# Kernel optimization log

Measured on AMD Instinct MI355X. Metric: run time of the kernel, lower is better.

Reference implementation:

```python
import jax
import jax.numpy as jnp
from jax import lax
import numpy as np

D_MODEL = 1024
BATCH = 2
SEQ = 8192
DEPTH = 4

GRID_W = 64
CTX_LEN = 256
EPS = 1e-6

POOL_WIDTH = 512
POOL_WINDOWS = (2, 4, 8, 16)
POOL_GROUP = POOL_WIDTH // len(POOL_WINDOWS)

HY_WIDTH = 512
HY_EMB = 33
HY_BANDS = (HY_EMB - 1) // 2
HY_FILTER_HIDDEN = 64

MLA_HEADS = 8
QK_NOPE = 64
QK_ROPE = 32
QK_DIM = QK_NOPE + QK_ROPE
V_HEAD = 64
Q_LORA = 384
KV_LORA = 256
MLA_SCALE = QK_DIM ** -0.5
ROPE_BASE = 10000.0
Q_BLOCK = 128

D_FF = 4 * D_MODEL
N_BRANCH = 3
N_MOD = 6

OFF_POOL = 0
OFF_HY = OFF_POOL + POOL_WIDTH
OFF_Q = OFF_HY + 3 * HY_WIDTH
OFF_KV = OFF_Q + Q_LORA
OFF_GATE = OFF_KV + KV_LORA + QK_ROPE
D_IN = OFF_GATE + N_BRANCH * D_MODEL


def rmsnorm(x, g):
    xf = x.astype(jnp.float32)
    y = xf * lax.rsqrt(jnp.mean(xf * xf, axis=-1, keepdims=True) + EPS)
    return (y * g.astype(jnp.float32)).astype(x.dtype)


def axial_rope_tables(n_rows):
    f32 = jnp.float32
    rows = jnp.repeat(jnp.arange(n_rows, dtype=f32), GRID_W)
    cols = jnp.tile(jnp.arange(GRID_W, dtype=f32), n_rows)
    half = QK_ROPE // 2
    inv = ROPE_BASE ** (-jnp.arange(0, half, 2, dtype=f32) / half)
    ar = rows[:, None] * inv
    ac = cols[:, None] * inv
    ang = jnp.concatenate([ar, ar, ac, ac], axis=-1)
    return jnp.cos(ang), jnp.sin(ang)


def apply_axial_rope(x, cos, sin):
    q = QK_ROPE // 4
    rot = jnp.concatenate([-x[..., q:2 * q], x[..., :q], -x[..., 3 * q:], x[..., 2 * q:3 * q]], axis=-1)
    return x * cos.astype(x.dtype) + rot * sin.astype(x.dtype)


def pool_mixer(p, w_group, scale):
    f32 = jnp.float32
    b_, L, _ = p.shape
    pf = p.astype(f32)
    cs = jnp.concatenate([jnp.zeros((b_, 1, POOL_WIDTH), f32), jnp.cumsum(pf, axis=1)], axis=1)
    t = jnp.arange(L)
    outs = []
    for gi, w in enumerate(POOL_WINDOWS):
        lo = jnp.clip(t - w // 2, 0, L)
        hi = jnp.clip(t + w // 2, 0, L)
        sl = slice(gi * POOL_GROUP, (gi + 1) * POOL_GROUP)
        csg = cs[:, :, sl]
        mean = (jnp.take(csg, hi, axis=1) - jnp.take(csg, lo, axis=1)) / (hi - lo).astype(f32)[None, :, None]
        outs.append(mean - pf[:, :, sl])
    u = jnp.stack(outs, axis=2).astype(p.dtype)
    u = jnp.einsum('blgc,gcd->blgd', u, w_group).reshape(b_, L, POOL_WIDTH)
    return u * scale


def short_conv(u, w, b):
    up = jnp.pad(u, ((0, 0), (1, 1), (0, 0)))
    return up[:, :-2] * w[0] + up[:, 1:-1] * w[1] + up[:, 2:] * w[2] + b


def hyena_filter(L, w1, b1, freq1, w2, b2, freq2, w3, decay):
    f32 = jnp.float32
    t = jnp.linspace(0.0, 1.0, L, dtype=f32)[:, None]
    omega = 2.0 * np.pi * jnp.arange(L, dtype=f32)[:, None] / L
    bands = jnp.linspace(1e-4, HY_BANDS - 1, HY_BANDS, dtype=f32)[None, :]
    z = jnp.concatenate([t, jnp.cos(omega * bands), -jnp.sin(omega * bands)], axis=-1)
    hid = jnp.sin(freq1.astype(f32) * (z @ w1.astype(f32) + b1.astype(f32)))
    hid = jnp.sin(freq2.astype(f32) * (hid @ w2.astype(f32) + b2.astype(f32)))
    h = (hid @ w3.astype(f32)).reshape(L, 2, HY_WIDTH)
    h = h * jnp.exp(-t[:, :, None] * jnp.abs(decay.astype(f32)))
    h_fwd, h_bwd = h[:, 0], h[1:, 1]
    l1 = jnp.sum(jnp.abs(h_fwd), axis=0) + jnp.sum(jnp.abs(h_bwd), axis=0)
    filt = jnp.concatenate([h_fwd, jnp.zeros((1, HY_WIDTH), f32), h_bwd[::-1]], axis=0)
    return filt / l1


def long_conv(u, filt):
    L = u.shape[1]
    u_f = jnp.fft.rfft(u.astype(jnp.float32), n=2 * L, axis=1)
    f_f = jnp.fft.rfft(filt, n=2 * L, axis=0)
    y = jnp.fft.irfft(u_f * f_f[None], n=2 * L, axis=1)[:, :L]
    return y.astype(u.dtype)


def hyena_mixer(u, lp):
    L = u.shape[1]
    x0, x1, v = jnp.split(short_conv(u, lp['hy_conv_w'], lp['hy_conv_b']), 3, axis=-1)
    filt = hyena_filter(L, lp['hy_f_w1'], lp['hy_f_b1'], lp['hy_f_freq1'], lp['hy_f_w2'],
                        lp['hy_f_b2'], lp['hy_f_freq2'], lp['hy_f_w3'], lp['hy_decay'])
    zv = v * x1
    return x0 * (long_conv(zv, filt) + zv * lp['hy_bias'])


def mla_query(c_q, q_norm_g, w_uq, cos, sin):
    b_, L, _ = c_q.shape
    q = (rmsnorm(c_q, q_norm_g) @ w_uq).reshape(b_, L, MLA_HEADS, QK_DIM)
    if cos is None:
        return q
    q_pe = apply_axial_rope(q[..., QK_NOPE:], cos[None, :, None, :], sin[None, :, None, :])
    return jnp.concatenate([q[..., :QK_NOPE], q_pe], axis=-1)


def mla_kv(c_kv, kv_norm_g, w_ukv, cos, sin):
    b_, L, _ = c_kv.shape
    kv = (rmsnorm(c_kv[..., :KV_LORA], kv_norm_g) @ w_ukv).reshape(b_, L, MLA_HEADS, QK_NOPE + V_HEAD)
    k_nope, v = kv[..., :QK_NOPE], kv[..., QK_NOPE:]
    k_pe = c_kv[..., KV_LORA:]
    if cos is not None:
        k_pe = apply_axial_rope(k_pe, cos[None], sin[None])
    k_pe = jnp.broadcast_to(k_pe[:, :, None, :], (b_, L, MLA_HEADS, QK_ROPE))
    return jnp.concatenate([k_nope, k_pe], axis=-1), v


def attend(q, k, v):
    s = jnp.einsum('bqhd,bkhd->bhqk', q, k).astype(jnp.float32) * MLA_SCALE
    p = jax.nn.softmax(s, axis=-1).astype(v.dtype)
    return jnp.einsum('bhqk,bkhd->bqhd', p, v)


def blocked_attend(q, k, v):
    b_, L, H, dk = q.shape
    qb = q.reshape(b_, L // Q_BLOCK, Q_BLOCK, H, dk).transpose(1, 0, 2, 3, 4)
    ob = lax.map(lambda qi: attend(qi, k, v), qb)
    return ob.transpose(1, 0, 2, 3, 4).reshape(b_, L, H, V_HEAD)


def token_mix(proj, k_ctx, v_ctx, lp, cos, sin):
    b_, L, _ = proj.shape
    ga, gb, gc = jnp.split(jax.nn.sigmoid(proj[..., OFF_GATE:]), N_BRANCH, axis=-1)
    a = pool_mixer(proj[..., OFF_POOL:OFF_HY], lp['pool_w'], lp['pool_scale']) @ lp['pool_out']
    b = hyena_mixer(proj[..., OFF_HY:OFF_Q], lp) @ lp['hy_out']
    q = mla_query(proj[..., OFF_Q:OFF_KV], lp['q_norm_g'], lp['w_uq'], cos, sin)
    if cos is None:
        o = attend(q, k_ctx, v_ctx)
    else:
        k_lat, v_lat = mla_kv(proj[..., OFF_KV:OFF_GATE], lp['kv_norm_g'], lp['w_ukv'], cos, sin)
        o = blocked_attend(q, jnp.concatenate([k_ctx, k_lat], axis=1), jnp.concatenate([v_ctx, v_lat], axis=1))
    cm = o.reshape(b_, L, MLA_HEADS * V_HEAD) @ lp['w_o']
    return (ga * a + gb * b + gc * cm) @ lp['w_out']


def sq_relu_mlp(x, w1, w2):
    return jnp.square(jax.nn.relu(x @ w1)) @ w2


def setup_inputs(seed: int = 0) -> dict:
    key = jax.random.key(seed)
    ks = iter(jax.random.split(key, 40))
    f32 = jnp.float32

    def nrm(shape, s):
        return jax.random.normal(next(ks), shape, f32) * s

    def gain(shape):
        return 1.0 + nrm(shape, 0.02)

    L_ = DEPTH
    return {
        'x': nrm((BATCH, SEQ, D_MODEL), 1.0),
        'c': nrm((BATCH, D_MODEL), 1.0),
        'ctx': nrm((BATCH, CTX_LEN, D_MODEL), 1.0),
        'c_ctx': nrm((D_MODEL,), 1.0),
        'w_mod': nrm((L_, D_MODEL, N_MOD * D_MODEL), 0.5 * D_MODEL ** -0.5),
        'b_mod': nrm((L_, N_MOD * D_MODEL), 0.02),
        'norm1_g': gain((L_, D_MODEL)),
        'norm2_g': gain((L_, D_MODEL)),
        'w_in': nrm((L_, D_MODEL, D_IN), D_MODEL ** -0.5),
        'pool_w': nrm((L_, len(POOL_WINDOWS), POOL_GROUP, POOL_GROUP), POOL_GROUP ** -0.5),
        'pool_scale': 1.0 + nrm((L_, POOL_WIDTH), 0.1),
        'pool_out': nrm((L_, POOL_WIDTH, D_MODEL), POOL_WIDTH ** -0.5),
        'hy_conv_w': nrm((L_, 3, 3 * HY_WIDTH), 3 ** -0.5),
        'hy_conv_b': nrm((L_, 3 * HY_WIDTH), 0.02),
        'hy_f_w1': nrm((L_, HY_EMB, HY_FILTER_HIDDEN), HY_EMB ** -0.5),
        'hy_f_b1': nrm((L_, HY_FILTER_HIDDEN), 0.1),
        'hy_f_freq1': 1.0 + nrm((L_, HY_FILTER_HIDDEN), 0.1),
        'hy_f_w2': nrm((L_, HY_FILTER_HIDDEN, HY_FILTER_HIDDEN), HY_FILTER_HIDDEN ** -0.5),
        'hy_f_b2': nrm((L_, HY_FILTER_HIDDEN), 0.1),
        'hy_f_freq2': 1.0 + nrm((L_, HY_FILTER_HIDDEN), 0.1),
        'hy_f_w3': nrm((L_, HY_FILTER_HIDDEN, 2 * HY_WIDTH), HY_FILTER_HIDDEN ** -0.5),
        'hy_decay': jax.random.uniform(next(ks), (L_, 2, HY_WIDTH), f32, 3.0, 15.0),
        'hy_bias': nrm((L_, HY_WIDTH), 0.5),
        'hy_out': nrm((L_, HY_WIDTH, D_MODEL), HY_WIDTH ** -0.5),
        'q_norm_g': gain((L_, Q_LORA)),
        'w_uq': nrm((L_, Q_LORA, MLA_HEADS * QK_DIM), Q_LORA ** -0.5),
        'kv_norm_g': gain((L_, KV_LORA)),
        'w_ukv': nrm((L_, KV_LORA, MLA_HEADS * (QK_NOPE + V_HEAD)), KV_LORA ** -0.5),
        'w_o': nrm((L_, MLA_HEADS * V_HEAD, D_MODEL), (MLA_HEADS * V_HEAD) ** -0.5),
        'w_out': nrm((L_, D_MODEL, D_MODEL), D_MODEL ** -0.5),
        'w_ff1': nrm((L_, D_MODEL, D_FF), D_MODEL ** -0.5),
        'w_ff2': nrm((L_, D_FF, D_MODEL), D_FF ** -0.5),
        'final_g': gain((D_MODEL,)),
    }


def reference(x, c, ctx, c_ctx, w_mod, b_mod, norm1_g, norm2_g, w_in, pool_w, pool_scale, pool_out,
              hy_conv_w, hy_conv_b, hy_f_w1, hy_f_b1, hy_f_freq1, hy_f_w2, hy_f_b2, hy_f_freq2, hy_f_w3,
              hy_decay, hy_bias, hy_out, q_norm_g, w_uq, kv_norm_g, w_ukv, w_o, w_out, w_ff1, w_ff2,
              final_g):
    ROWS = x.shape[1] // GRID_W
    cos, sin = axial_rope_tables(ROWS)
    s_lat = jax.nn.silu(c)
    s_ctx = jax.nn.silu(c_ctx)
    h, hc = x, ctx
    for l in range(DEPTH):
        lp = {
            'pool_w': pool_w[l], 'pool_scale': pool_scale[l], 'pool_out': pool_out[l],
            'hy_conv_w': hy_conv_w[l], 'hy_conv_b': hy_conv_b[l],
            'hy_f_w1': hy_f_w1[l], 'hy_f_b1': hy_f_b1[l], 'hy_f_freq1': hy_f_freq1[l],
            'hy_f_w2': hy_f_w2[l], 'hy_f_b2': hy_f_b2[l], 'hy_f_freq2': hy_f_freq2[l],
            'hy_f_w3': hy_f_w3[l], 'hy_decay': hy_decay[l], 'hy_bias': hy_bias[l], 'hy_out': hy_out[l],
            'q_norm_g': q_norm_g[l], 'w_uq': w_uq[l], 'kv_norm_g': kv_norm_g[l], 'w_ukv': w_ukv[l],
            'w_o': w_o[l], 'w_out': w_out[l],
        }
        last = l == DEPTH - 1
        sh1, sc1, g1, sh2, sc2, g2 = jnp.split((s_lat @ w_mod[l] + b_mod[l])[:, None, :], N_MOD, axis=-1)
        mod_c = s_ctx @ w_mod[l] + b_mod[l]
        sh1c, sc1c = mod_c[:D_MODEL], mod_c[D_MODEL:2 * D_MODEL]
        xn = rmsnorm(h, norm1_g[l]) * (1 + sc1) + sh1
        xnc = rmsnorm(hc, norm1_g[l]) * (1 + sc1c) + sh1c
        if last:
            proj_c = None
            ckv_c = xnc @ w_in[l][:, OFF_KV:OFF_GATE]
# ... rest of the reference not shown
```

## Files before the change

kernel.hip:

```cpp
#include <hip/hip_runtime.h>
#include <hip/hip_cooperative_groups.h>
#include <cstdio>
namespace cg = cooperative_groups;

typedef unsigned short u16;
using bf16x8 = __attribute__((ext_vector_type(8))) short;
using f32x4 = __attribute__((ext_vector_type(4))) float;
using f32x16 = __attribute__((ext_vector_type(16))) float;

constexpr int D = 1024, SEQ = 8192, CTX = 256, SP = 8448, MROWS = 16896, NMT = 66;
constexpr int DIN = 5792, DINP = 5888, DFF = 4096;
constexpr int OFF_HY = 512, OFF_Q = 2048, OFF_KV = 2432, OFF_GATE = 2720;
constexpr int NT = 512;
constexpr float EPS = 1e-6f;

constexpr size_t WS_H = 0;
constexpr size_t WS_PROJ = WS_H + (size_t)MROWS * D * 4;
constexpr size_t WS_U = WS_PROJ + (size_t)MROWS * DINP * 2;
constexpr size_t WS_Y = WS_U + (size_t)MROWS * 512 * 2;
constexpr size_t WS_O = WS_Y + (size_t)MROWS * 512 * 2;
constexpr size_t WS_Q = WS_O + (size_t)MROWS * 512 * 2;
constexpr size_t WS_K = WS_Q + (size_t)16 * SP * 96 * 2;
constexpr size_t WS_VT = WS_K + (size_t)16 * SP * 96 * 2;
constexpr size_t WS_ZV = WS_VT + (size_t)16 * 64 * SP * 2;
// ... 223 lines not shown
                                          int brow, int bcol, char* shm, const EpiT& epi) {
  const int tid = tid_l(), wid = tid >> 6, lane = tid & 63, wr = wid >> 2, wc = wid & 3, fr = lane & 15, fq = lane >> 4;
  f32x4 acc[8][4];
#pragma unroll
  for (int m = 0; m < 8; ++m)
#pragma unroll
    for (int n = 0; n < 4; ++n) acc[m][n] = (f32x4){0.f, 0.f, 0.f, 0.f};
  gemm_core<8>(A, lda, Bt, ldb, K, brow, bcol, shm, acc);
#define EPI_LOOP(CALL)                                                                              \
  _Pragma("unroll") for (int m = 0; m < 8; ++m) _Pragma("unroll") for (int n = 0; n < 4; ++n) {      \
    const int row = brow + wr * 128 + m * 16 + fq * 4, col = bcol + wc * 64 + n * 16 + fr;           \
    const f32x4 v = acc[m][n];                                                                        \
    CALL;                                                                                             \
  }
  if (epi.mode == EM_PROJ) { EPI_LOOP(epi.proj(row, col, v)) }
  else if (epi.mode == EM_SQRELU) { EPI_LOOP(epi.sqrelu(row, col, v)) }
  else if (epi.mode == EM_RESID_AT) { EPI_LOOP(epi.resid(row, col, v)) }
  else if (epi.mode == EM_RESID) {
    float* h = (float*)(epi.ws + WS_H);
    float g4[4];
#pragma unroll
    for (int n = 0; n < 4; ++n) g4[n] = epi.gate[grp_of_row(brow) * 6144 + bcol + wc * 64 + n * 16 + fr];
    float hv[8][4][4];
    float* hp0 = h + (size_t)(brow + wr * 128 + fq * 4) * D + bcol + wc * 64 + fr;
#define H_LOAD(m) _Pragma("unroll") for (int n = 0; n < 4; ++n) _Pragma("unroll") for (int j = 0; j < 4; ++j) hv[m][n][j] = hp0[(size_t)((m) * 16 + j) * D + n * 16]
#define H_STORE(m) _Pragma("unroll") for (int n = 0; n < 4; ++n) _Pragma("unroll") for (int j = 0; j < 4; ++j) hp0[(size_t)((m) * 16 + j) * D + n * 16] = hv[m][n][j] + g4[n] * acc[m][n][j]
    H_LOAD(0); H_LOAD(1);
    SCHED();
    H_STORE(0); H_LOAD(2); SCHED();
    H_STORE(1); H_LOAD(3); SCHED();
    H_STORE(2); H_LOAD(4); SCHED();
    H_STORE(3); H_LOAD(5); SCHED();
    H_STORE(4); H_LOAD(6); SCHED();
    H_STORE(5); H_LOAD(7); SCHED();
    H_STORE(6); H_STORE(7);
#undef H_LOAD
#undef H_STORE
  }
  else if (epi.mode == EM_FILT) { EPI_LOOP(epi.filt(row, col, v)) }
  else if (epi.mode == EM_Q) { EPI_LOOP(epi.q(row, col, v)) }
  else { EPI_LOOP(epi.kv(row, col, v)) }
#undef EPI_LOOP
}

__device__ __forceinline__ void mix_tile(const Ctx& p, int l, int pm, int pn, char* shm) {
  constexpr int TILE_A = 128 * 64 * 2, TILE_BB = 256 * 64 * 2, STAGE = TILE_A + TILE_BB;
  const int tid = tid_l(), wid = tid >> 6, lane = tid & 63, wr = wid >> 2, wc = wid & 3, fr = lane & 15, fq = lane >> 4;
  const int brow = pm * 128, bcol = pn * 256;
  const u16* projb = (const u16*)(p.ws + WS_PROJ);
  char* wo = (char*)p.out;
#define SA(b) (shm + (b) * STAGE)
#define SB(b) (shm + (b) * STAGE + TILE_A)
#define MIX_STAGE(buf, kt)                                                                                               \
  do {                                                                                                                   \
    const int br_ = (kt) >> 3, ko_ = ((kt) & 7) * 64;                                                                    \
    const u16* Ab_ = (const u16*)(p.ws + (br_ == 0 ? WS_U : br_ == 1 ? WS_Y : WS_O)) + (size_t)brow * 512 + ko_;         \
    const u16* Bb_ = (br_ == 0 ? (const u16*)(p.ws + WS_WPE) + (size_t)l * 1024 * 512 : (const u16*)(wo + (br_ == 1 ? WO_HY : WO_WO))) + (size_t)bcol * 512 + ko_;        \
    _Pragma("unroll") for (int i = 0; i < 4; ++i) {                                                                      \
      int sR_, sC_; stage_rc(wid * 1024 + i * 8192 + lane * 16, sR_, sC_);                                              \
      if (i < 2)                                                                                                         \
        __builtin_amdgcn_global_load_lds((const unsigned*)(Ab_ + sR_ * 512 + sC_),                           \
                                         (unsigned*)(SA(buf) + wid * 1024 + i * 8192), 16, 0, 0);                        \
      __builtin_amdgcn_global_load_lds((const unsigned*)(Bb_ + sR_ * 512 + sC_),                             \
                                       (unsigned*)(SB(buf) + wid * 1024 + i * 8192), 16, 0, 0);                          \
    }                                                                                                                    \
  } while (0)
  f32x4 tot[4][4], acc[4][4];
#pragma unroll
  for (int m = 0; m < 4; ++m)
#pragma unroll
    for (int n = 0; n < 4; ++n) { tot[m][n] = (f32x4){0.f, 0.f, 0.f, 0.f}; acc[m][n] = (f32x4){0.f, 0.f, 0.f, 0.f}; }
  MIX_STAGE(0, 0);
  MIX_STAGE(1, 1);
  WAIT_V(6);
  RAW_BARRIER();
  int cur = 0;
#pragma unroll 1
  for (int br = 0; br < 3; ++br) {
    unsigned gpk[4][4][2];
    const u16* gp = projb + (size_t)(brow + wr * 64 + fq * 4) * DINP + OFF_GATE + br * 1024 + bcol + wc * 64 + fr;
#define GATE_LOAD(m)                                                                                   \
    _Pragma("unroll") for (int n = 0; n < 4; ++n) _Pragma("unroll") for (int j2 = 0; j2 < 2; ++j2) {       \
      unsigned lo = gp[(size_t)((m) * 16 + 2 * j2) * DINP + n * 16], hi = gp[(size_t)((m) * 16 + 2 * j2 + 1) * DINP + n * 16]; \
      gpk[m][n][j2] = lo | (hi << 16);                                                                     \
    }
    GATE_LOAD(0); GATE_LOAD(1); GATE_LOAD(2);
#pragma unroll 1
    for (int kk = 0; kk < 8; ++kk) {
      const int t = br * 8 + kk;
      { int nx = cur + 2; if (nx >= 3) nx -= 3; if (t + 2 < 24) MIX_STAGE(nx, t + 2); }
#pragma unroll
      for (int ks = 0; ks < 2; ++ks) {
        bf16x8 At[2], Bf[4];
#pragma unroll
        for (int n = 0; n < 4; ++n) Bf[n] = *(const bf16x8*)(SB(cur) + lds_byte(wc * 64 + n * 16 + fr, ks * 32 + fq * 8));
#pragma unroll
        for (int mh = 0; mh < 2; ++mh) {
#pragma unroll
          for (int m = 0; m < 2; ++m) At[m] = *(const bf16x8*)(SA(cur) + lds_byte(wr * 64 + (mh * 2 + m) * 16 + fr, ks * 32 + fq * 8));
#pragma unroll
          for (int m = 0; m < 2; ++m)
#pragma unroll
            for (int n = 0; n < 4; ++n) acc[mh * 2 + m][n] = __builtin_amdgcn_mfma_f32_16x16x32_bf16(At[m], Bf[n], acc[mh * 2 + m][n], 0, 0, 0);
          SCHED();
        }
      }
      if (t + 2 < 24) WAIT_V(6); else WAIT_V(0);
      RAW_BARRIER();
      cur = (cur == 2) ? 0 : cur + 1;
    }
    GATE_LOAD(3);
#undef GATE_LOAD
#pragma unroll
    for (int m = 0; m < 4; ++m)
#pragma unroll
      for (int n = 0; n < 4; ++n)
#pragma unroll
        for (int j = 0; j < 4; ++j) {
          const unsigned w = gpk[m][n][j >> 1];
          const float gv = __uint_as_float((j & 1) ? (w & 0xffff0000u) : (w << 16));
          tot[m][n][j] += acc[m][n][j] / (1.f + __expf(-gv));
          acc[m][n][j] = 0.f;
        }
  }
  u16* mixb = (u16*)(p.ws + WS_ZV);
#pragma unroll
  for (int m = 0; m < 4; ++m)
#pragma unroll
    for (int n = 0; n < 4; ++n)
#pragma unroll
      for (int j = 0; j < 4; ++j)
        mixb[(size_t)(brow + wr * 64 + m * 16 + fq * 4 + j) * D + bcol + wc * 64 + n * 16 + fr] = f2bf(tot[m][n][j]);
#undef SA
#undef SB
#undef MIX_STAGE
}

__device__ __forceinline__ void tile_map(int t, int nM, int nN, int& pm, int& pn) {
  int nwg = nM * nN, wgid = t;
  {
    int q = nwg / 8, r = nwg % 8, xcd = wgid % 8, off = wgid / 8;
    wgid = (xcd < r ? xcd * (q + 1) : r * (q + 1) + (xcd - r) * q) + off;
  }
  int nig = 8 * nN, gid = wgid / nig, fm = gid * 8, gsz = min(nM - fm, 8);
  pm = fm + ((wgid % nig) % gsz);
  pn = (wgid % nig) / gsz;
}

__device__ __forceinline__ void p0_misc(const Ctx& p) {
  const int gtid = blockIdx.x * NT + tid_l(), gn = gridDim.x * NT;
  float4* h4 = (float4*)(p.ws + WS_H);
  const float4* x4 = (const float4*)pin(p, 0);
  const float4* c4 = (const float4*)pin(p, 2);
  for (int i = gtid; i < MROWS * 256; i += gn) {
    int m = i >> 8, q = i & 255, b = m / SP, pos = m - b * SP;
    float4 v = (pos < CTX) ? c4[(size_t)(b * CTX + pos) * 256 + q] : x4[(size_t)(b * SEQ + pos - CTX) * 256 + q];
    h4[i] = v;
  }
  float2* rope = (float2*)(p.ws + WS_ROPE);
  for (int i = gtid; i < 1024; i += gn) {
    int idx = i >> 3, f = i & 7;
    float inv = powf(10000.f, -(float)f / 8.f);
    float a = (float)idx * inv;
    rope[i] = make_float2(cosf(a), sinf(a));
  }
  {
    u16* w3t = (u16*)(p.ws + WS_W3T);
    const float* w3 = pin(p, 20);
    for (int i = gtid; i < 4 * 1024 * 64; i += gn) { int l = i >> 16, c2 = (i >> 6) & 1023, k = i & 63; w3t[i] = f2bf(w3[((size_t)l * 64 + k) * 1024 + c2]); }
  }
  float2* tw = (float2*)(p.ws + WS_TW);
  for (int i = gtid; i < 16384; i += gn) {
    float s, c;
    sincospif(-(float)i / 8192.f, &s, &c);
    tw[i] = make_float2(c, s);
  }
}

__device__ __forceinline__ void p0_mod_task(const Ctx& p, int task, char* smem) {
  float* s = (float*)smem;
  float* red = s + 3072;
  const int tid = tid_l();
  const int l = task / 48, chunk = task - l * 48;
  for (int i = tid; i < 3072; i += NT) {
    int g = i >> 10, k = i & 1023;
    float cv = (g < 2) ? pin(p, 1)[g * 1024 + k] : pin(p, 3)[k];
    s[i] = cv / (1.f + __expf(-cv));
  }
  __syncthreads();
  const int kq = tid >> 7, col = tid & 127, n = chunk * 128 + col;
  const float* W = pin(p, 4) + (size_t)l * 1024 * 6144 + n;
  float a0 = 0.f, a1 = 0.f, a2 = 0.f;
#pragma unroll 32
  for (int k = kq * 256; k < kq * 256 + 256; ++k) {
    float w = W[(size_t)k * 6144];
    a0 += s[k] * w; a1 += s[1024 + k] * w; a2 += s[2048 + k] * w;
  }
  red[(kq * 3 + 0) * 128 + col] = a0;
  red[(kq * 3 + 1) * 128 + col] = a1;
  red[(kq * 3 + 2) * 128 + col] = a2;
  __syncthreads();
  if (tid < 384) {
    int g = tid >> 7, c2 = tid & 127, n2 = chunk * 128 + c2;
    float v = red[(0 * 3 + g) * 128 + c2] + red[(1 * 3 + g) * 128 + c2] + red[(2 * 3 + g) * 128 + c2] + red[(3 * 3 + g) * 128 + c2];
    ((float*)(p.ws + WS_MOD))[(size_t)(l * 3 + g) * 6144 + n2] = v + pin(p, 5)[l * 6144 + n2];
  }
  __syncthreads();
}

__device__ __forceinline__ void p0_hid_task(const Ctx& p, int task, char* smem) {
  float* zs = (float*)smem;
  float* h1 = zs + 8 * 36;
  float* w1s = h1 + 8 * 64;
  float* w2s = w1s + 33 * 64;
  const int tid = tid_l(), tl = tid >> 6, j = tid & 63;
  const int l = task / 132, r = task - l * 132;
  const bool isctx = r >= 128;
  const int L = isctx ? 256 : 8192;
  const int tbase = (isctx ? (r - 128) : r) * 64;
  for (int i = tid; i < 33 * 64; i += NT) w1s[i] = pin(p, 14)[l * 33 * 64 + i];
  for (int i = tid; i < 64 * 64; i += NT) w2s[i] = pin(p, 17)[l * 64 * 64 + i];
  const float b1 = pin(p, 15)[l * 64 + j], f1 = pin(p, 16)[l * 64 + j], b2 = pin(p, 18)[l * 64 + j], f2 = pin(p, 19)[l * 64 + j];
  __syncthreads();
  for (int sub = 0; sub < 8; ++sub) {
    const int t = tbase + sub * 8 + tl;
    if (j < 33) {
      float z;
      if (j == 0) z = (float)t / (float)(L - 1);
      else {
        int i = (j - 1) & 15;
        float band = 1e-4f + (float)i * ((15.f - 1e-4f) / 15.f);
        float omega = 6.2831855f * (float)t / (float)L;
        float a = omega * band;
        z = (j <= 16) ? cosf(a) : -sinf(a);
      }
      zs[tl * 36 + j] = z;
    }
    __syncthreads();
    {
      float a = b1;
#pragma unroll
      for (int k = 0; k < 33; ++k) a += zs[tl * 36 + k] * w1s[k * 64 + j];
      h1[tl * 64 + j] = sinf(f1 * a);
    }
    __syncthreads();
    {
      float a = b2;
#pragma unroll 16
      for (int k = 0; k < 64; ++k) a += h1[tl * 64 + k] * w2s[k * 64 + j];
      float v = sinf(f2 * a);
      if (isctx) ((float*)(p.ws + WS_HID2C))[((size_t)l * 64 + j) * 256 + t] = v;
      else ((u16*)(p.ws + WS_HID2))[((size_t)l * 8192 + t) * 64 + j] = f2bf(v);
    }
  }
  __syncthreads();
}

struct WtItem { const float* W; u16* WT; int K, N, k0, n0; };
__device__ __forceinline__ WtItem wt_decode(const Ctx& p, int l, int r) {
  char* wo = (char*)p.out;
  WtItem it;
  int nblk;
  if (r < 1472) { it.W = pin(p, 8) + (size_t)l * 1024 * DIN; it.K = 1024; it.N = DIN; it.WT = (u16*)(wo + WO_IN); nblk = 92; }
  else if ((r -= 1472) < 1024) { it.W = pin(p, 30) + (size_t)l * 1024 * 4096; it.K = 1024; it.N = 4096; it.WT = (u16*)(wo + WO_FF1); nblk = 64; }
  else if ((r -= 1024) < 1024) { it.W = pin(p, 31) + (size_t)l * 4096 * 1024; it.K = 4096; it.N = 1024; it.WT = (u16*)(wo + WO_FF2); nblk = 16; }
  else if ((r -= 1024) < 256) { it.W = pin(p, 29) + (size_t)l * 1024 * 1024; it.K = 1024; it.N = 1024; it.WT = (u16*)(wo + WO_OUT); nblk = 16; }
  else if ((r -= 256) < 128) { it.W = pin(p, 23) + (size_t)l * 512 * 1024; it.K = 512; it.N = 1024; it.WT = (u16*)(wo + WO_HY); nblk = 16; }
  else if ((r -= 128) < 128) { it.W = pin(p, 28) + (size_t)l * 512 * 1024; it.K = 512; it.N = 1024; it.WT = (u16*)(wo + WO_WO); nblk = 16; }
  else if ((r -= 128) < 72) { it.W = pin(p, 25) + (size_t)l * 384 * 768; it.K = 384; it.N = 768; it.WT = (u16*)(wo + WO_UQ); nblk = 12; }
  else { r -= 72; it.W = pin(p, 27) + (size_t)l * 256 * 1024; it.K = 256; it.N = 1024; it.WT = (u16*)(wo + WO_UKV); nblk = 16; }
  const int kb = r / nblk, nb2 = r - kb * nblk;
  it.k0 = kb * 64; it.n0 = nb2 * 64;
  return it;
}
__device__ __forceinline__ void wt_load(const WtItem& it, int tid, float (&v)[8]) {
  const int nn = tid & 63, kq = tid >> 6;
  const bool ok = it.n0 + nn < it.N;
  const float* src = it.W + (size_t)(it.k0 + kq) * it.N + it.n0 + (ok ? nn : 0);
#pragma unroll
  for (int r = 0; r < 8; ++r) { float x = src[(size_t)(r * 8) * it.N]; v[r] = ok ? x : 0.f; }
}
__device__ __forceinline__ void wt_phase(const Ctx& p, int l, char* smem) {
  float* tile = (float*)smem;
  const int tid = tid_l();
  const int bid = blockIdx.x, nb = gridDim.x;
  int t = bid;
  if (t >= 4168) return;
  WtItem cur = wt_decode(p, l, t);
  float v[8];
  wt_load(cur, tid, v);
#pragma unroll 1
  while (true) {
    const int tn = t + nb;
    const bool more = tn < 4168;
    WtItem nxt = cur;
    float vn[8];
    if (more) { nxt = wt_decode(p, l, tn); wt_load(nxt, tid, vn); }
#pragma unroll
    for (int r = 0; r < 8; ++r) tile[(r * 8 + (tid >> 6)) * 65 + (tid & 63)] = v[r];
    __syncthreads();
    {
      int n = tid >> 3, kc = (tid & 7) * 8;
      uint4 o;
      o.x = pk2(tile[(kc + 0) * 65 + n], tile[(kc + 1) * 65 + n]);
      o.y = pk2(tile[(kc + 2) * 65 + n], tile[(kc + 3) * 65 + n]);
      o.z = pk2(tile[(kc + 4) * 65 + n], tile[(kc + 5) * 65 + n]);
// ... 265 lines not shown
template <bool INV, int LQ>
__device__ __forceinline__ void fft_pass(float2* X, const float2* __restrict__ tw, const float2 (&twr)[6], int tid) {
  constexpr int q = 1 << LQ;
  if (LQ == 12) {
    float2 w[8];
#pragma unroll
    for (int b8 = 0; b8 < 8; ++b8) w[b8] = tw[b8 * NT + tid];
#pragma unroll
    for (int b8 = 0; b8 < 8; ++b8) { int u = b8 * NT + tid; if (INV) bf_inv(X, u, q, w[b8]); else bf_fwd(X, u, q, w[b8]); }
  } else if (LQ == 10) {
#pragma unroll 2
    for (int b8 = 0; b8 < 8; ++b8) {
      int u = b8 * NT + tid, j = u & 1023, base = ((u >> 10) << 12) + j;
      float2 w = (b8 & 1) ? twr[1] : twr[0];
      if (INV) bf_inv(X, base, q, w); else bf_fwd(X, base, q, w);
    }
  } else {
    const int j = tid & (q - 1);
    const float2 w = (LQ == 0) ? make_float2(1.f, 0.f) : twr[2 + (8 - LQ) / 2];
#pragma unroll 2
    for (int b8 = 0; b8 < 8; ++b8) {
      int u = b8 * NT + tid, base = ((u >> LQ) << (LQ + 2)) + j;
      if (INV) bf_inv(X, base, q, w); else bf_fwd(X, base, q, w);
    }
  }
  __syncthreads();
}
__device__ __forceinline__ void fft_load_tw(const float2* __restrict__ tw, int tid, float2 (&twr)[6]) {
  twr[0] = tw[tid << 2];
  twr[1] = tw[(512 + tid) << 2];
  twr[2] = tw[(tid & 255) << 4];
  twr[3] = tw[(tid & 63) << 6];
  twr[4] = tw[(tid & 15) << 8];
  twr[5] = tw[(tid & 3) << 10];
}
__device__ __forceinline__ void fft_dif(float2* X, const float2* __restrict__ tw, const float2 (&twr)[6]) {
  const int tid = tid_l();
  fft_pass<false, 12>(X, tw, twr, tid); fft_pass<false, 10>(X, tw, twr, tid); fft_pass<false, 8>(X, tw, twr, tid); fft_pass<false, 6>(X, tw, twr, tid);
  fft_pass<false, 4>(X, tw, twr, tid); fft_pass<false, 2>(X, tw, twr, tid); fft_pass<false, 0>(X, tw, twr, tid);
}
__device__ __forceinline__ void fft_dit_inv(float2* X, const float2* __restrict__ tw, const float2 (&twr)[6]) {
  const int tid = tid_l();
  fft_pass<true, 0>(X, tw, twr, tid); fft_pass<true, 2>(X, tw, twr, tid); fft_pass<true, 4>(X, tw, twr, tid); fft_pass<true, 6>(X, tw, twr, tid);
  fft_pass<true, 8>(X, tw, twr, tid); fft_pass<true, 10>(X, tw, twr, tid); fft_pass<true, 12>(X, tw, twr, tid);
}
__device__ __forceinline__ float block_sum(float v, float* red) {
  v = wave_sum(v);
  __syncthreads();
  { const int tb = tid_l(); if ((tb & 63) == 0) red[tb >> 6] = v; }
  __syncthreads();
  float s = red[0] + red[1] + red[2] + red[3] + red[4] + red[5] + red[6] + red[7];
  __syncthreads();
  return s;
}

__device__ __forceinline__ void fft_task(const Ctx& p, int l, int c, char* smem) {
  float2* X = (float2*)smem;
  float* aux = (float*)(smem + AUX_OFF);
  float* red = aux + 128;
  const int tid = tid_l();
  const float2* tw = (const float2*)(p.ws + WS_TW);
  float2 twr[6];
  fft_load_tw(tw, tid, twr);
  const float* w3 = pin(p, 20) + (size_t)l * 64 * 1024;
  if (tid < 64) { aux[tid] = w3[tid * 1024 + c]; aux[64 + tid] = w3[tid * 1024 + 512 + c]; }
  __syncthreads();
  const float dF = fabsf(pin(p, 21)[(l * 2 + 0) * 512 + c]), dB = fabsf(pin(p, 21)[(l * 2 + 1) * 512 + c]);
  const float bias = pin(p, 22)[l * 512 + c];
  float2* zp = (float2*)(p.ws + WS_ZV) + (size_t)c * SP;
  float l1 = 0.f;
  {
    const u16* ff = (const u16*)((const char*)p.out + WO_FILT) + (size_t)c * 8192 + tid;
    const u16* fb = ff + (size_t)512 * 8192;
    u16 rf[16], rb[16];
#pragma unroll
    for (int i = 0; i < 16; ++i) { rf[i] = ff[i * NT]; rb[i] = fb[i * NT]; }
#pragma unroll
    for (int i = 0; i < 16; ++i) {
      int t = i * NT + tid;
      float tl = (float)t * (1.f / 8191.f);
      float hf = bf2f(rf[i]) * expf(-tl * dF);
      float hb = bf2f(rb[i]) * expf(-tl * dB);
      X[xi(t)] = make_float2(hf, 0.f);
      if (t >= 1) { X[xi(16384 - t)] = make_float2(hb, 0.f); l1 += fabsf(hf) + fabsf(hb); }
      else { X[xi(8192)] = make_float2(0.f, 0.f); l1 += fabsf(hf); }
    }
  }
  float l1tot = block_sum(l1, red);
  fft_dif(X, tw, twr);
  float2 F[32];
  {
    float s = 1.f / (l1tot * 16384.f);
#pragma unroll
    for (int i = 0; i < 32; ++i) { float2 v = X[xi(i * NT + tid)]; F[i] = make_float2(v.x * s, v.y * s); }
  }
  __syncthreads();
#pragma unroll 8
  for (int i = 0; i < 16; ++i) {
    int t = i * NT + tid;
    X[xi(t)] = zp[CTX + t];
    X[xi(8192 + t)] = make_float2(0.f, 0.f);
  }
  __syncthreads();
  fft_dif(X, tw, twr);
#pragma unroll
  for (int i = 0; i < 32; ++i) { int idx = xi(i * NT + tid); X[idx] = cmul(X[idx], F[i]); }
  __syncthreads();
  fft_dit_inv(X, tw, twr);
  {
    float2 zz[16];
#pragma unroll
    for (int i = 0; i < 16; ++i) zz[i] = zp[CTX + i * NT + tid];
#pragma unroll
    for (int i = 0; i < 16; ++i) {
      int t = i * NT + tid;
      float2 y = X[xi(t)];
      zp[CTX + t] = make_float2(y.x + bias * zz[i].x, y.y + bias * zz[i].y);
    }
  }
  __syncthreads();
  {
    float* hFc = (float*)smem;
    float* hBc = hFc + 256;
    float2* zc = (float2*)(hBc + 256);
    float l1c = 0.f;
    if (tid < 256) {
      int t = tid;
      const float* hc = (const float*)(p.ws + WS_HID2C) + (size_t)l * 64 * 256 + t;
      float hf = 0.f, hb = 0.f;
#pragma unroll 16
      for (int k = 0; k < 64; ++k) { float v = hc[k * 256]; hf += v * aux[k]; hb += v * aux[64 + k]; }
      float tl = (float)t * (1.f / 255.f);
      hf *= expf(-tl * dF);
      hb *= expf(-tl * dB);
      hFc[t] = hf;
      hBc[t] = hb;
      l1c = fabsf(hf) + (t >= 1 ? fabsf(hb) : 0.f);
      zc[t] = zp[t];
    }
    float l1ct = block_sum(l1c, red);
    const int bb = tid >> 8, t = tid & 255;
    float acc = 0.f;
    for (int s = 0; s < 256; ++s) {
      float kf = (s <= t) ? hFc[t - s] : hBc[s - t];
      float2 z = zc[s];
      acc += kf * (bb ? z.y : z.x);
    }
    float2 z = zc[t];
    ((float*)zp)[t * 2 + bb] = acc / l1ct + bias * (bb ? z.y : z.x);
    __syncthreads();
  }
}

constexpr int AT_KP = 208, AT_VP = 136, AT_STAGE = 64 * AT_KP + 64 * AT_VP;
__device__ __forceinline__ void attn_task(const Ctx& p, int bh, int qb, char* smem) {
  const int tid = tid_l(), wid = tid >> 6, lane = tid & 63, r = lane & 31, hh = lane >> 5;
  const u16* Qp = (const u16*)(p.ws + WS_Q) + ((size_t)bh * SP + qb * 256) * 96;
  const u16* Kp = (const u16*)(p.ws + WS_K) + (size_t)bh * SP * 96;
  const u16* Vp = (const u16*)(p.ws + WS_VT) + (size_t)bh * 64 * SP;
  const int nkt = (qb == 0) ? 4 : 132;
  bf16x8 qf[6];
#pragma unroll
  for (int ks = 0; ks < 6; ++ks) qf[ks] = *(const bf16x8*)(Qp + (size_t)(wid * 32 + r) * 96 + ks * 16 + hh * 8);
  f32x16 o0, o1;
#pragma unroll
  for (int i = 0; i < 16; ++i) { o0[i] = 0.f; o1[i] = 0.f; }
  float mrun = 0.f, lrun = 0.f;
  const u16* src[3];
  int dst[3], kstep[3];
#pragma unroll
  for (int i = 0; i < 3; ++i) {
    int ch = tid + i * NT;
    if (ch < 768) { int row = ch / 12, cc = ch - row * 12; src[i] = Kp + (size_t)row * 96 + cc * 8; dst[i] = row * AT_KP + cc * 16; kstep[i] = 64 * 96; }
    else { int v = ch - 768, row = (v >> 3) & 63, cc = v & 7; src[i] = Vp + (size_t)row * SP + cc * 8; dst[i] = 64 * AT_KP + row * AT_VP + cc * 16; kstep[i] = 64; }
  }
  const bool has3 = tid < 256;
  uint4 st[3];
#define AT_LOAD(t)                                                                                   \
  do {                                                                                               \
    st[0] = *(const uint4*)(src[0] + (size_t)(t) * kstep[0]);                                        \
    st[1] = *(const uint4*)(src[1] + (size_t)(t) * kstep[1]);                                        \
    if (has3) st[2] = *(const uint4*)(src[2] + (size_t)(t) * kstep[2]);                              \
  } while (0)
#define AT_WRITE1(i, base)                                                                           \
  do {                                                                                               \
    uint2* d_ = (uint2*)((base) + dst[i]);                                                           \
    d_[0] = make_uint2(st[i].x, st[i].y);                                                            \
    d_[1] = make_uint2(st[i].z, st[i].w);                                                            \
  } while (0)
#define AT_WRITE(buf)                                                                                \
  do {                                                                                               \
    char* base_ = smem + (buf) * AT_STAGE;                                                           \
    AT_WRITE1(0, base_); AT_WRITE1(1, base_);                                                        \
    if (has3) AT_WRITE1(2, base_);                                                                   \
  } while (0)
  AT_LOAD(0);
  AT_WRITE(0);
  __syncthreads();
  for (int t = 0; t < nkt; ++t) {
    const int cur = t & 1;
    if (t + 1 < nkt) AT_LOAD(t + 1);
    const char* Ks = smem + cur * AT_STAGE;
    const char* Vs = Ks + 64 * AT_KP;
    f32x16 s0, s1;
    {
      const float nm = -mrun;
#pragma unroll
      for (int i = 0; i < 16; ++i) { s0[i] = nm; s1[i] = nm; }
    }
#pragma unroll
    for (int ks = 0; ks < 6; ++ks) {
      bf16x8 a0 = *(const bf16x8*)(Ks + r * AT_KP + ks * 32 + hh * 16);
      s0 = __builtin_amdgcn_mfma_f32_32x32x16_bf16(a0, qf[ks], s0, 0, 0, 0);
    }
#pragma unroll
    for (int ks = 0; ks < 6; ++ks) {
      bf16x8 a1 = *(const bf16x8*)(Ks + (32 + r) * AT_KP + ks * 32 + hh * 16);
      s1 = __builtin_amdgcn_mfma_f32_32x32x16_bf16(a1, qf[ks], s1, 0, 0, 0);
    }
    float ps = 0.f, pmx = 0.f;
#pragma unroll
    for (int i = 0; i < 16; ++i) { s0[i] = __builtin_amdgcn_exp2f(s0[i]); ps += s0[i]; pmx = fmaxf(pmx, s0[i]); }
#pragma unroll
    for (int sI = 0; sI < 2; ++sI) {
      union { bf16x8 v; unsigned u[4]; } pu;
#pragma unroll
      for (int j = 0; j < 4; ++j) pu.u[j] = pk2(s0[8 * sI + 2 * j], s0[8 * sI + 2 * j + 1]);
      const int koff = (16 * sI + 4 * hh) * 2;
      union { bf16x8 v; uint2 h2[2]; } va, vb;
      va.h2[0] = *(const uint2*)(Vs + r * AT_VP + koff);
      va.h2[1] = *(const uint2*)(Vs + r * AT_VP + koff + 16);
      vb.h2[0] = *(const uint2*)(Vs + (32 + r) * AT_VP + koff);
      vb.h2[1] = *(const uint2*)(Vs + (32 + r) * AT_VP + koff + 16);
      o0 = __builtin_amdgcn_mfma_f32_32x32x16_bf16(va.v, pu.v, o0, 0, 0, 0);
      o1 = __builtin_amdgcn_mfma_f32_32x32x16_bf16(vb.v, pu.v, o1, 0, 0, 0);
    }
#pragma unroll
    for (int i = 0; i < 16; ++i) { s1[i] = __builtin_amdgcn_exp2f(s1[i]); ps += s1[i]; pmx = fmaxf(pmx, s1[i]); }
#pragma unroll
    for (int sI = 0; sI < 2; ++sI) {
      union { bf16x8 v; unsigned u[4]; } pu;
#pragma unroll
      for (int j = 0; j < 4; ++j) pu.u[j] = pk2(s1[8 * sI + 2 * j], s1[8 * sI + 2 * j + 1]);
      const int koff = (32 + 16 * sI + 4 * hh) * 2;
      union { bf16x8 v; uint2 h2[2]; } va, vb;
      va.h2[0] = *(const uint2*)(Vs + r * AT_VP + koff);
      va.h2[1] = *(const uint2*)(Vs + r * AT_VP + koff + 16);
      vb.h2[0] = *(const uint2*)(Vs + (32 + r) * AT_VP + koff);
      vb.h2[1] = *(const uint2*)(Vs + (32 + r) * AT_VP + koff + 16);
      o0 = __builtin_amdgcn_mfma_f32_32x32x16_bf16(va.v, pu.v, o0, 0, 0, 0);
      o1 = __builtin_amdgcn_mfma_f32_32x32x16_bf16(vb.v, pu.v, o1, 0, 0, 0);
    }
    lrun += ps;
    pmx = fmaxf(pmx, shx(pmx, 32));
    if (__any(pmx > 256.f)) {
      const float delta = pmx > 256.f ? ceilf(__log2f(pmx)) : 0.f;
      const float alpha = __builtin_amdgcn_exp2f(-delta);
      mrun += delta;
      lrun *= alpha;
#pragma unroll
      for (int i = 0; i < 16; ++i) { o0[i] *= alpha; o1[i] *= alpha; }
    }
    if (t + 1 < nkt) AT_WRITE(cur ^ 1);
    __syncthreads();
  }
  const float ltot = lrun + shx(lrun, 32);
  const float inv = 1.f / ltot;
  const int b = bh >> 3, head = bh & 7;
  u16* Op = (u16*)(p.ws + WS_O) + ((size_t)b * SP + qb * 256 + wid * 32 + r) * 512 + head * 64;
#pragma unroll
  for (int g = 0; g < 4; ++g) {
    uint2 w0, w1;
    w0.x = pk2(o0[4 * g] * inv, o0[4 * g + 1] * inv);
    w0.y = pk2(o0[4 * g + 2] * inv, o0[4 * g + 3] * inv);
    w1.x = pk2(o1[4 * g] * inv, o1[4 * g + 1] * inv);
    w1.y = pk2(o1[4 * g + 2] * inv, o1[4 * g + 3] * inv);
    *(uint2*)(Op + 8 * g + 4 * hh) = w0;
    *(uint2*)(Op + 32 + 8 * g + 4 * hh) = w1;
  }
#undef AT_LOAD
#undef AT_WRITE
#undef AT_WRITE1
}

__device__ __forceinline__ void hypost_task(const Ctx& p, int task, char* smem) {
  const int tid = tid_l(), lane = tid & 63, wid = tid >> 6;
  const int tile64 = task >> 1, ch0 = (task & 1) * 256;
  const int m0 = tile64 * 64, b = m0 / SP, pos0 = m0 - b * SP;
  float* T = (float*)smem;
  const float* ZV = (const float*)(p.ws + WS_ZV);
#pragma unroll 8
  for (int cc = 0; cc < 32; ++cc) {
    int c = wid * 32 + cc;
    T[c * 65 + lane] = ZV[((size_t)(ch0 + c) * SP + pos0 + lane) * 2 + b];
  }
  __syncthreads();
  u16* Y = (u16*)(p.ws + WS_Y);
  const int c = tid & 255, th = tid >> 8;
  u16* yp = Y + (size_t)(m0 + th * 32) * 512 + ch0 + c;
  u16 yv[32];
#pragma unroll
  for (int i = 0; i < 32; ++i) yv[i] = yp[(size_t)i * 512];
#pragma unroll
  for (int i = 0; i < 32; ++i) yp[(size_t)i * 512] = f2bf(bf2f(yv[i]) * T[c * 65 + th * 32 + i]);
  __syncthreads();
}

#ifndef PHMASK
#define PHMASK 0xFFFF
#endif
#define PHON(k) (((PHMASK) >> (k)) & 1)
constexpr int NPH = 1 + 4 * 10 + 1;
__global__ void __launch_bounds__(NT, 2) mega(Params prm) {
  __shared__ __attribute__((aligned(1024))) char smem[LDS_BYTES];
  cg::grid_group grid = cg::this_grid();
  const int bid = blockIdx.x, nb = gridDim.x;
  {
    unsigned long long* it = (unsigned long long*)(smem + AUX_OFF + 6144);
    if (threadIdx.x < 33) it[threadIdx.x] = (unsigned long long)prm.in[threadIdx.x];
    __syncthreads();
  }
  if (prm.ph_lo == 0) {
    Ctx p;
    p.intab = (const unsigned long long*)(smem + AUX_OFF + 6144);
    p.ws = prm.ws;
    p.out = prm.out;
    const int bid = blockIdx.x, nb = gridDim.x;
      if (PHON(10)) {
      p0_misc(p);
      for (int t = bid; t < 192; t += nb) p0_mod_task(p, t, smem);
      for (int t = bid; t < 528; t += nb) p0_hid_task(p, t, smem);
      for (int t = bid; t < 128; t += nb) { const int w = (t + 64) & 127; wpe_task(p, w >> 5, w & 31, smem); }
      }
  }
  unsigned nbar = 0;
  for (int ph = prm.ph_lo; ph < prm.ph_hi; ++ph) {
    Ctx p;
    p.intab = (const unsigned long long*)(smem + AUX_OFF + 6144);
    p.ws = prm.ws;
    p.out = prm.out;
    asm volatile("" : "+s"(p.ws), "+s"(p.out));
    float* modall = (float*)(p.ws + WS_MOD);
    u16* proj = (u16*)(p.ws + WS_PROJ);
    u16* xn = (u16*)(p.ws + WS_U);
    char* wo = (char*)p.out;
    if (ph == 0) {
    } else if (ph == NPH - 1) {
      if (PHON(11)) final_norm(p);
    } else {
      const int l = (ph - 1) / 10, sp = (ph - 1) % 10;
      const float* modl = modall + (size_t)l * 3 * 6144;
      GD* tab = (GD*)(smem + AUX_OFF + 4096);
      int ng = 0, nN0 = 0, nN1 = 0, nsplit = 1;
      bool seq = false;
      const float* gate = modl;
      if (sp == 0 && PHON(0)) {
        wt_phase(p, l, smem);
        norm_rows(p, pin(p, 6) + l * 1024, modl, 0, 1, xn);
      } else if (sp == 1 && PHON(1)) {
        if (threadIdx.x == 0) tab[0] = GD{xn, 1024, (const u16*)(wo + WO_IN), 1024, 1024, 23, EM_PROJ, 1};
        ng = 1; nN0 = 23;
      } else if (sp == 2 && PHON(2)) {
        for (int t = bid; t < 264 * 6; t += nb) premix_task(p, l, t, smem);
        {
          Epi ef{EM_FILT, p.ws, gate, nullptr, (u16*)(wo + WO_FILT)};
          const u16* hA = (const u16*)(p.ws + WS_HID2) + (size_t)l * 8192 * 64;
          const u16* wB = (const u16*)(p.ws + WS_W3T) + (size_t)l * 1024 * 64;
#pragma unroll 1
          for (int t = nb - 1 - bid; t < 128; t += nb) gemm_tile(hA, 64, wB, 64, 64, (t >> 2) * 256, (t & 3) * 256, smem, ef);
        }
      } else if (sp == 3 && PHON(3)) {
        for (int t = bid; t < 512; t += nb) fft_task(p, l, t, smem);
        if (threadIdx.x == 0) {
          tab[0] = GD{proj + OFF_Q, DINP, (const u16*)(wo + WO_UQ), 384, 384, 3, EM_Q, 1};
          tab[1] = GD{proj + OFF_KV, DINP, (const u16*)(wo + WO_UKV), 256, 256, 4, EM_KV, 1};
        }
        ng = 2; nN0 = 3; nN1 = 4;
        for (int i = tid_l(); i < 1024; i += NT) ((float2*)(smem + 131072))[i] = ((const float2*)(p.ws + WS_ROPE))[i];
      } else if (sp == 4 && PHON(4)) {
        for (int t = bid; t < 528; t += nb) {
          int bh, qb;
          if (t < 512) { int rnd = t >> 8, w = t & 255; bh = (w & 7) + 8 * rnd; qb = 1 + (w >> 3); }
          else { bh = t - 512; qb = 0; }
          attn_task(p, bh, qb, smem);
        }
        for (int t = bid; t < 528; t += nb) hypost_task(p, t, smem);
      } else if (sp == 5 && PHON(5)) {
        for (int t = bid; t < 8 * 68; t += nb) {
          const int x = t & 7, g = t >> 3, pm = (g >> 2) * 8 + x;
          if (pm < 132) mix_tile(p, l, pm, g & 3, smem);
        }
      } else if (sp == 6 && PHON(6)) {
        if (threadIdx.x == 0) tab[0] = GD{(const u16*)(p.ws + WS_ZV), 1024, (const u16*)(wo + WO_OUT), 1024, 1024, 4, EM_RESID, 4};
        ng = 1; nN0 = 4; nsplit = 4;
        gate = modl + 2 * 1024;
      } else if (sp == 7 && PHON(7)) {
        norm_rows(p, pin(p, 7) + l * 1024, modl, 3, 4, xn);
      } else if (sp == 8 && PHON(8)) {
        if (threadIdx.x == 0) tab[0] = GD{xn, 1024, (const u16*)(wo + WO_FF1), 1024, 1024, 16, EM_SQRELU, 1};
        ng = 1; nN0 = 16;
      } else if (sp == 9 && PHON(9)) {
        if (threadIdx.x == 0) tab[0] = GD{proj, DFF, (const u16*)(wo + WO_FF2), 4096, 4096, 4, EM_RESID, 8};
        ng = 1; nN0 = 4; nsplit = 8;
        gate = modl + 5 * 1024;
      }
      if (ng > 0) {
        __syncthreads();
        const int nt0 = (nsplit > 1) ? (64 * nN0 + 2 * nN0 * nsplit) : NMT * nN0, ntot = seq ? nt0 : nt0 + NMT * nN1;
        const int nseq = seq ? ng : 1;
        const int nitems = ((ntot - bid + nb - 1) / nb) * nseq;
#pragma unroll 1
        for (int it = 0; it < nitems; ++it) {
          int t = bid + (it / nseq) * nb, gi = it % nseq, tt = t;
          if (!seq && t >= nt0) { gi = 1; tt = t - nt0; }
          const volatile GD* gp = tab + gi;
          unsigned long long a64 = (unsigned long long)gp->A, b64 = (unsigned long long)gp->Bt;
          a64 = ((unsigned long long)(unsigned)__builtin_amdgcn_readfirstlane((unsigned)(a64 >> 32)) << 32) | (unsigned long long)(unsigned)__builtin_amdgcn_readfirstlane((unsigned)a64);
          b64 = ((unsigned long long)(unsigned)__builtin_amdgcn_readfirstlane((unsigned)(b64 >> 32)) << 32) | (unsigned long long)(unsigned)__builtin_amdgcn_readfirstlane((unsigned)b64);
          const int lda = __builtin_amdgcn_readfirstlane(gp->lda), ldb = __builtin_amdgcn_readfirstlane(gp->ldb);
          const int K = __builtin_amdgcn_readfirstlane(gp->K), nN = __builtin_amdgcn_readfirstlane(gp->nN);
          const int ks = __builtin_amdgcn_readfirstlane(gp->ks);
          const int mode = __builtin_amdgcn_readfirstlane(gp->mode);
          int pm, pn, Kuse = K, emode = mode;
          if (ks > 1) {
            const int nlat = 64 * nN;
            if (tt < nlat) { int pm64; tile_map(tt, 64, nN, pm64, pn); pm = (pm64 >> 5) * 33 + 1 + (pm64 & 31); }
            else {
              int u = tt - nlat, kp = u % ks, tile = u / ks;
              pm = (tile / nN) * 33; pn = tile % nN;
              Kuse = K / ks; emode = EM_RESID_AT;
              a64 += (unsigned long long)kp * Kuse * 2; b64 += (unsigned long long)kp * Kuse * 2;
            }
          } else tile_map(tt, NMT, nN, pm, pn);
          Epi e{emode, p.ws, gate, (const float2*)(smem + 131072), nullptr};
          gemm_tile((const u16*)a64, lda, (const u16*)b64, ldb, Kuse, pm * 256, pn * 256, smem, e);
// ... 40 lines not shown
```

Baseline: 7.709 ms.

## Double attention KV tile to 128 keys and interleave QK with softmax-PV

The attention task now stages 128 keys per iteration instead of 64, which halves the number of loop iterations and barriers. Within each tile, the QK MFMAs for the next 32-key block are issued (at raised wave priority) before the exp/PV work on the previous block, so matrix and vector work can overlap. The rescale check also runs once per 128 keys. The cost is more shared memory per stage, more staging registers, and a larger window between max updates, which raises overflow risk in the lazy-rescale scheme. An unroll pragma is also added to the initial copy loop.

Result: no change. 7.679 ms (-0.4%).

```diff
diff --git a/kernel.hip b/kernel.hip
--- a/kernel.hip
+++ b/kernel.hip
@@ -399,6 +399,7 @@
   float4* h4 = (float4*)(p.ws + WS_H);
   const float4* x4 = (const float4*)pin(p, 0);
   const float4* c4 = (const float4*)pin(p, 2);
+#pragma unroll 8
   for (int i = gtid; i < MROWS * 256; i += gn) {
     int m = i >> 8, q = i & 255, b = m / SP, pos = m - b * SP;
     float4 v = (pos < CTX) ? c4[(size_t)(b * CTX + pos) * 256 + q] : x4[(size_t)(b * SEQ + pos - CTX) * 256 + q];
@@ -970,13 +971,13 @@
   }
 }
 
-constexpr int AT_KP = 208, AT_VP = 136, AT_STAGE = 64 * AT_KP + 64 * AT_VP;
+constexpr int AT_KT = 128, AT_KP = 208, AT_VP = 264, AT_STAGE = AT_KT * AT_KP + 64 * AT_VP;
 __device__ __forceinline__ void attn_task(const Ctx& p, int bh, int qb, char* smem) {
   const int tid = tid_l(), wid = tid >> 6, lane = tid & 63, r = lane & 31, hh = lane >> 5;
   const u16* Qp = (const u16*)(p.ws + WS_Q) + ((size_t)bh * SP + qb * 256) * 96;
   const u16* Kp = (const u16*)(p.ws + WS_K) + (size_t)bh * SP * 96;
   const u16* Vp = (const u16*)(p.ws + WS_VT) + (size_t)bh * 64 * SP;
-  const int nkt = (qb == 0) ? 4 : 132;
+  const int nkt = (qb == 0) ? 2 : 66;
   bf16x8 qf[6];
 #pragma unroll
   for (int ks = 0; ks < 6; ++ks) qf[ks] = *(const bf16x8*)(Qp + (size_t)(wid * 32 + r) * 96 + ks * 16 + hh * 8);
@@ -984,34 +985,49 @@
 #pragma unroll
   for (int i = 0; i < 16; ++i) { o0[i] = 0.f; o1[i] = 0.f; }
   float mrun = 0.f, lrun = 0.f;
-  const u16* src[3];
-  int dst[3], kstep[3];
-#pragma unroll
-  for (int i = 0; i < 3; ++i) {
+  const u16* src[5];
+  int dst[5];
+#pragma unroll
+  for (int i = 0; i < 5; ++i) {
     int ch = tid + i * NT;
-    if (ch < 768) { int row = ch / 12, cc = ch - row * 12; src[i] = Kp + (size_t)row * 96 + cc * 8; dst[i] = row * AT_KP + cc * 16; kstep[i] = 64 * 96; }
-    else { int v = ch - 768, row = (v >> 3) & 63, cc = v & 7; src[i] = Vp + (size_t)row * SP + cc * 8; dst[i] = 64 * AT_KP + row * AT_VP + cc * 16; kstep[i] = 64; }
-  }
-  const bool has3 = tid < 256;
-  uint4 st[3];
+    if (i < 3) { int row = ch / 12, cc = ch - row * 12; src[i] = Kp + (size_t)row * 96 + cc * 8; dst[i] = row * AT_KP + cc * 16; }
+    else { int v = ch - 1536, row = v >> 4, cc = v & 15; src[i] = Vp + (size_t)row * SP + cc * 8; dst[i] = AT_KT * AT_KP + row * AT_VP + cc * 16; }
+  }
+  uint4 st[5];
 #define AT_LOAD(t)                                                                                   \
   do {                                                                                               \
-    st[0] = *(const uint4*)(src[0] + (size_t)(t) * kstep[0]);                                        \
-    st[1] = *(const uint4*)(src[1] + (size_t)(t) * kstep[1]);                                        \
-    if (has3) st[2] = *(const uint4*)(src[2] + (size_t)(t) * kstep[2]);                              \
-  } while (0)
-#define AT_WRITE1(i, base)                                                                           \
-  do {                                                                                               \
-    uint2* d_ = (uint2*)((base) + dst[i]);                                                           \
-    d_[0] = make_uint2(st[i].x, st[i].y);                                                            \
-    d_[1] = make_uint2(st[i].z, st[i].w);                                                            \
+    _Pragma("unroll") for (int i = 0; i < 5; ++i) st[i] = *(const uint4*)(src[i] + (size_t)(t) * (i < 3 ? AT_KT * 96 : AT_KT)); \
   } while (0)
 #define AT_WRITE(buf)                                                                                \
   do {                                                                                               \
     char* base_ = smem + (buf) * AT_STAGE;                                                           \
-    AT_WRITE1(0, base_); AT_WRITE1(1, base_);                                                        \
-    if (has3) AT_WRITE1(2, base_);                                                                   \
+    _Pragma("unroll") for (int i = 0; i < 5; ++i) {                                                  \
+      uint2* d_ = (uint2*)(base_ + dst[i]);                                                          \
+      d_[0] = make_uint2(st[i].x, st[i].y);                                                          \
+      d_[1] = make_uint2(st[i].z, st[i].w);                                                          \
+    }                                                                                                \
   } while (0)
+#define AT_QK(S, kb)                                                                                 \
+  __builtin_amdgcn_s_setprio(1);                                                                     \
+  _Pragma("unroll") for (int ks = 0; ks < 6; ++ks) {                                                 \
+    bf16x8 a_ = *(const bf16x8*)(Ks + ((kb) * 32 + r) * AT_KP + ks * 32 + hh * 16);                  \
+    S = __builtin_amdgcn_mfma_f32_32x32x16_bf16(a_, qf[ks], S, 0, 0, 0);                             \
+  }                                                                                                  \
+  __builtin_amdgcn_s_setprio(0);
+#define AT_SOFT_PV(S, kb)                                                                            \
+  _Pragma("unroll") for (int i = 0; i < 16; ++i) { S[i] = __builtin_amdgcn_exp2f(S[i]); ps += S[i]; pmx = fmaxf(pmx, S[i]); } \
+  _Pragma("unroll") for (int sI = 0; sI < 2; ++sI) {                                                 \
+    union { bf16x8 v; unsigned u[4]; } pu;                                                           \
+    _Pragma("unroll") for (int j = 0; j < 4; ++j) pu.u[j] = pk2(S[8 * sI + 2 * j], S[8 * sI + 2 * j + 1]); \
+    const int koff = ((kb) * 32 + 16 * sI + 4 * hh) * 2;                                             \
+    union { bf16x8 v; uint2 h2[2]; } va, vb;                                                         \
+    va.h2[0] = *(const uint2*)(Vs + r * AT_VP + koff);                                               \
+    va.h2[1] = *(const uint2*)(Vs + r * AT_VP + koff + 16);                                          \
+    vb.h2[0] = *(const uint2*)(Vs + (32 + r) * AT_VP + koff);                                        \
+    vb.h2[1] = *(const uint2*)(Vs + (32 + r) * AT_VP + koff + 16);                                   \
+    o0 = __builtin_amdgcn_mfma_f32_32x32x16_bf16(va.v, pu.v, o0, 0, 0, 0);                           \
+    o1 = __builtin_amdgcn_mfma_f32_32x32x16_bf16(vb.v, pu.v, o1, 0, 0, 0);                           \
+  }
   AT_LOAD(0);
   AT_WRITE(0);
   __syncthreads();
@@ -1019,56 +1035,26 @@
     const int cur = t & 1;
     if (t + 1 < nkt) AT_LOAD(t + 1);
     const char* Ks = smem + cur * AT_STAGE;
-    const char* Vs = Ks + 64 * AT_KP;
-    f32x16 s0, s1;
-    {
-      const float nm = -mrun;
-#pragma unroll
-      for (int i = 0; i < 16; ++i) { s0[i] = nm; s1[i] = nm; }
-    }
-#pragma unroll
-    for (int ks = 0; ks < 6; ++ks) {
-      bf16x8 a0 = *(const bf16x8*)(Ks + r * AT_KP + ks * 32 + hh * 16);
-      s0 = __builtin_amdgcn_mfma_f32_32x32x16_bf16(a0, qf[ks], s0, 0, 0, 0);
-    }
-#pragma unroll
-    for (int ks = 0; ks < 6; ++ks) {
-      bf16x8 a1 = *(const bf16x8*)(Ks + (32 + r) * AT_KP + ks * 32 + hh * 16);
-      s1 = __builtin_amdgcn_mfma_f32_32x32x16_bf16(a1, qf[ks], s1, 0, 0, 0);
-    }
+    const char* Vs = Ks + AT_KT * AT_KP;
+    const float nm = -mrun;
+    f32x16 sA, sB;
     float ps = 0.f, pmx = 0.f;
 #pragma unroll
-    for (int i = 0; i < 16; ++i) { s0[i] = __builtin_amdgcn_exp2f(s0[i]); ps += s0[i]; pmx = fmaxf(pmx, s0[i]); }
-#pragma unroll
-    for (int sI = 0; sI < 2; ++sI) {
-      union { bf16x8 v; unsigned u[4]; } pu;
-#pragma unroll
-      for (int j = 0; j < 4; ++j) pu.u[j] = pk2(s0[8 * sI + 2 * j], s0[8 * sI + 2 * j + 1]);
-      const int koff = (16 * sI + 4 * hh) * 2;
-      union { bf16x8 v; uint2 h2[2]; } va, vb;
-      va.h2[0] = *(const uint2*)(Vs + r * AT_VP + koff);
-      va.h2[1] = *(const uint2*)(Vs + r * AT_VP + koff + 16);
-      vb.h2[0] = *(const uint2*)(Vs + (32 + r) * AT_VP + koff);
-      vb.h2[1] = *(const uint2*)(Vs + (32 + r) * AT_VP + koff + 16);
-      o0 = __builtin_amdgcn_mfma_f32_32x32x16_bf16(va.v, pu.v, o0, 0, 0, 0);
-      o1 = __builtin_amdgcn_mfma_f32_32x32x16_bf16(vb.v, pu.v, o1, 0, 0, 0);
-    }
-#pragma unroll
-    for (int i = 0; i < 16; ++i) { s1[i] = __builtin_amdgcn_exp2f(s1[i]); ps += s1[i]; pmx = fmaxf(pmx, s1[i]); }
-#pragma unroll
-    for (int sI = 0; sI < 2; ++sI) {
-      union { bf16x8 v; unsigned u[4]; } pu;
-#pragma unroll
-      for (int j = 0; j < 4; ++j) pu.u[j] = pk2(s1[8 * sI + 2 * j], s1[8 * sI + 2 * j + 1]);
-      const int koff = (32 + 16 * sI + 4 * hh) * 2;
-      union { bf16x8 v; uint2 h2[2]; } va, vb;
-      va.h2[0] = *(const uint2*)(Vs + r * AT_VP + koff);
-      va.h2[1] = *(const uint2*)(Vs + r * AT_VP + koff + 16);
-      vb.h2[0] = *(const uint2*)(Vs + (32 + r) * AT_VP + koff);
-      vb.h2[1] = *(const uint2*)(Vs + (32 + r) * AT_VP + koff + 16);
-      o0 = __builtin_amdgcn_mfma_f32_32x32x16_bf16(va.v, pu.v, o0, 0, 0, 0);
-      o1 = __builtin_amdgcn_mfma_f32_32x32x16_bf16(vb.v, pu.v, o1, 0, 0, 0);
-    }
+    for (int i = 0; i < 16; ++i) sA[i] = nm;
+    AT_QK(sA, 0)
+#pragma unroll
+    for (int i = 0; i < 16; ++i) sB[i] = nm;
+    AT_QK(sB, 1)
+    AT_SOFT_PV(sA, 0)
+#pragma unroll
+    for (int i = 0; i < 16; ++i) sA[i] = nm;
+    AT_QK(sA, 2)
+    AT_SOFT_PV(sB, 1)
+#pragma unroll
+    for (int i = 0; i < 16; ++i) sB[i] = nm;
+    AT_QK(sB, 3)
+    AT_SOFT_PV(sA, 2)
+    AT_SOFT_PV(sB, 3)
     lrun += ps;
     pmx = fmaxf(pmx, shx(pmx, 32));
     if (__any(pmx > 256.f)) {
@@ -1098,7 +1084,8 @@
   }
 #undef AT_LOAD
 #undef AT_WRITE
-#undef AT_WRITE1
+#undef AT_QK
+#undef AT_SOFT_PV
 }
 
 __device__ __forceinline__ void hypost_task(const Ctx& p, int task, char* smem) {
```
